# Kernel tuning notes

Hardware: AMD Instinct MI355X
Metric: run time of the kernel (lower is better)

## Reference

```python
"""One inference step of a hybrid streaming encoder (Hymba-style parallel head groups), DEPTH layers.

Trunk: input LayerNorm, then per layer
  combined input projection -> [multi-scale causal pooling group (512 ch) | mLSTM matrix-memory group (4 heads x 128)]
  -> concat -> output projection -> x = LN(alpha*x + mix)   (DeepNorm post-LN)
  -> SwiGLU FFN -> x = LN(alpha*x + ffn)

Inputs:
  x_prompt      (BATCH, SEQ, D_MODEL)          first SEQ frames of BATCH new streams, positions 0..SEQ-1
  x_sample      (DEC_BATCH, DEC_SEQ, D_MODEL)  next frames of DEC_BATCH running streams, positions PAST_LEN..
  state_pool    (DEPTH, DEC_BATCH, POOL_HIST, POOL_WIDTH)          last POOL_HIST pooling-input rows
  state_mlstm_C (DEPTH, DEC_BATCH, MLSTM_HEADS, HEAD_DIM, HEAD_DIM) stabilised matrix memory (key x value)
  state_mlstm_n (DEPTH, DEC_BATCH, MLSTM_HEADS, HEAD_DIM)           stabilised normaliser
  state_mlstm_m (DEPTH, DEC_BATCH, MLSTM_HEADS)                     running-max stabiliser
  followed by the weights.
Returns (y_prompt, y_sample, pool_prompt, C_prompt, n_prompt, m_prompt, pool_sample, C_sample, n_sample, m_sample):
  y_prompt (BATCH, SEQ, D_MODEL); y_sample (DEC_BATCH, DEC_SEQ, D_MODEL);
  pool_* (DEPTH, B, POOL_HIST, POOL_WIDTH); C_* (DEPTH, B, H, HEAD_DIM, HEAD_DIM); n_* (DEPTH, B, H, HEAD_DIM); m_* (DEPTH, B, H)
  with B = BATCH for the prompt group and B = DEC_BATCH for the sample group.
"""
import jax, jax.numpy as jnp
from jax import lax
import numpy as np

D_MODEL = 1024
BATCH = 8
SEQ = 8192
DEPTH = 1
DEC_BATCH = 32
DEC_SEQ = 32
PAST_LEN = 1024

CHUNK = 64
MIX_WIDTH = D_MODEL
POOL_WIDTH = MIX_WIDTH // 2
POOL_WINDOWS = (2, 4, 8, 16)
POOL_GROUPS = len(POOL_WINDOWS)
POOL_GROUP_WIDTH = POOL_WIDTH // POOL_GROUPS
POOL_HIST = max(POOL_WINDOWS) - 1
MLSTM_WIDTH = MIX_WIDTH - POOL_WIDTH
MLSTM_HEADS = 4
HEAD_DIM = MLSTM_WIDTH // MLSTM_HEADS
D_FF = -(-8 * D_MODEL // (3 * 256)) * 256
IN_COLS = POOL_WIDTH + 4 * MLSTM_WIDTH + 2 * MLSTM_HEADS
SPLITS = [int(s) for s in np.cumsum([POOL_WIDTH, MLSTM_WIDTH, MLSTM_WIDTH, MLSTM_WIDTH, MLSTM_WIDTH, MLSTM_HEADS])]
ALPHA = (2.0 * DEPTH) ** 0.25
BETA = (8.0 * DEPTH) ** -0.25
LN_EPS = 1e-5


def layer_norm(x, g, b):
    xf = x.astype(jnp.float32)
    mu = jnp.mean(xf, axis=-1, keepdims=True)
    var = jnp.mean(jnp.square(xf - mu), axis=-1, keepdims=True)
    y = (xf - mu) * lax.rsqrt(var + LN_EPS) * g.astype(jnp.float32) + b.astype(jnp.float32)
    return y.astype(x.dtype)


def pool_mixer(u, hist, pos0, w_pool, pool_scale):
    T = u.shape[1]
    ext = jnp.concatenate([hist.astype(u.dtype), u], axis=1)
    extf = ext.astype(jnp.float32)
    cs = jnp.pad(jnp.cumsum(extf, axis=1), ((0, 0), (1, 0), (0, 0)))
    end = cs[:, POOL_HIST + 1:POOL_HIST + 1 + T]
    idx = pos0 + jnp.arange(T) + 1
    outs = []
    for g, w in enumerate(POOL_WINDOWS):
        ch = slice(g * POOL_GROUP_WIDTH, (g + 1) * POOL_GROUP_WIDTH)
        start = cs[:, POOL_HIST + 1 - w:POOL_HIST + 1 - w + T, ch]
        cnt = jnp.minimum(idx, w).astype(jnp.float32)[None, :, None]
        outs.append((end[..., ch] - start) / cnt - extf[:, POOL_HIST:, ch])
    d = jnp.stack(outs, axis=2)
    p = jnp.einsum('btgc,gcd->btgd', d, w_pool.astype(jnp.float32)).reshape(u.shape)
    p = p * pool_scale.astype(jnp.float32)
    return p.astype(u.dtype), ext[:, -POOL_HIST:]


def mlstm_chunk(carry, inp):
    C, n, m = carry
    q, k, v, ig, logf = inp
    L = q.shape[2]
    b = jnp.cumsum(logf, axis=-1)
    m_t = b + jnp.maximum(m[..., None], lax.cummax(ig - b, axis=2))
    dec = jnp.exp(b + m[..., None] - m_t)
    causal = jnp.tril(jnp.ones((L, L), dtype=bool))
    log_d = b[..., :, None] - b[..., None, :] + ig[..., None, :] - m_t[..., :, None]
    dmat = jnp.exp(jnp.where(causal, log_d, -jnp.inf))
    s = jnp.einsum('bhtd,bhsd->bhts', q, k) * dmat
    num = dec[..., None] * jnp.einsum('bhtk,bhkv->bhtv', q, C) + jnp.einsum('bhts,bhsv->bhtv', s, v)
    den = dec * jnp.einsum('bhtk,bhk->bht', q, n) + jnp.sum(s, axis=-1)
    h = num / jnp.maximum(jnp.abs(den), jnp.exp(-m_t))[..., None]
    m_new = m_t[..., -1]
    w_state = jnp.exp(b[..., -1] + m - m_new)
    w_row = jnp.exp(b[..., -1:] - b + ig - m_new[..., None])
    C_new = w_state[..., None, None] * C + jnp.einsum('bhs,bhsk,bhsv->bhkv', w_row, k, v)
    n_new = w_state[..., None] * n + jnp.einsum('bhs,bhsk->bhk', w_row, k)
    return (C_new, n_new, m_new), h


def mlstm_mixer(q, k, v, o, ig, fg, C0, n0, m0, norm_g):
    B, T, _ = q.shape
    L = min(T, CHUNK)
    nc = T // L
    f32 = jnp.float32

    def heads(a):
        return a.reshape(B, nc, L, MLSTM_HEADS, HEAD_DIM).transpose(1, 0, 3, 2, 4).astype(f32)

    def gates(a):
        return a.reshape(B, nc, L, MLSTM_HEADS).transpose(1, 0, 3, 2).astype(f32)

    xs = (heads(q), heads(k) * (HEAD_DIM ** -0.5), heads(v), gates(ig), jax.nn.log_sigmoid(gates(fg)))
    carry, hs = lax.scan(mlstm_chunk, (C0.astype(f32), n0.astype(f32), m0.astype(f32)), xs)
    h = hs.transpose(1, 0, 3, 2, 4).reshape(B, T, MLSTM_HEADS, HEAD_DIM)
    mu = jnp.mean(h, axis=-1, keepdims=True)
    var = jnp.mean(jnp.square(h - mu), axis=-1, keepdims=True)
    h = ((h - mu) * lax.rsqrt(var + LN_EPS)).reshape(B, T, MLSTM_WIDTH)
    h = h * norm_g.astype(f32) * jax.nn.sigmoid(o.astype(f32))
    return h.astype(q.dtype), carry


def trunk_layer(x, pool_hist, C0, n0, m0, pos0, w_in, b_in, w_pool, pool_scale, mlstm_norm_g, w_out,
                ln1_g, ln1_b, w_gate, w_up, w_down, ln2_g, ln2_b):
    proj = x @ w_in + b_in
    u, q, k, v, o, ig, fg = jnp.split(proj, SPLITS, axis=-1)
    p_out, pool_new = pool_mixer(u, pool_hist, pos0, w_pool, pool_scale)
    m_out, (C, n, m) = mlstm_mixer(q, k, v, o, ig, fg, C0, n0, m0, mlstm_norm_g)
    mix = jnp.concatenate([p_out, m_out], axis=-1) @ w_out
    h = layer_norm(ALPHA * x + mix, ln1_g, ln1_b)
    ff = (jax.nn.silu(h @ w_gate) * (h @ w_up)) @ w_down
    y = layer_norm(ALPHA * h + ff, ln2_g, ln2_b)
    dt = x.dtype
    return y, (pool_new.astype(dt), C.astype(dt), n.astype(dt), m.astype(dt))


def setup_inputs(seed: int = 0) -> dict:
    key = jax.random.key(seed)
    ks = jax.random.split(key, 24)
    f32 = jnp.float32

    def nrm(k, shape, s):
        return jax.random.normal(k, shape, f32) * s

    x_prompt = nrm(ks[0], (BATCH, SEQ, D_MODEL), 1.0)
    x_sample = nrm(ks[1], (DEC_BATCH, DEC_SEQ, D_MODEL), 1.0)
    state_pool = nrm(ks[2], (DEPTH, DEC_BATCH, POOL_HIST, POOL_WIDTH), 1.0)
    state_mlstm_C = nrm(ks[3], (DEPTH, DEC_BATCH, MLSTM_HEADS, HEAD_DIM, HEAD_DIM), 0.3)
    state_mlstm_n = nrm(ks[4], (DEPTH, DEC_BATCH, MLSTM_HEADS, HEAD_DIM), 0.3)
    state_mlstm_m = nrm(ks[5], (DEPTH, DEC_BATCH, MLSTM_HEADS), 1.0)
    ln_in_g = 1.0 + nrm(ks[6], (D_MODEL,), 0.02)
    ln_in_b = nrm(ks[7], (D_MODEL,), 0.01)
    col_scale = jnp.ones((IN_COLS,), f32).at[SPLITS[2]:SPLITS[3]].set(BETA)
    w_in = nrm(ks[8], (DEPTH, D_MODEL, IN_COLS), D_MODEL ** -0.5) * col_scale
    f_bias = jnp.concatenate([jnp.zeros((IN_COLS - MLSTM_HEADS,), f32), jnp.linspace(3.0, 6.0, MLSTM_HEADS)])
    b_in = nrm(ks[9], (DEPTH, IN_COLS), 0.01) + f_bias
    w_pool = nrm(ks[10], (DEPTH, POOL_GROUPS, POOL_GROUP_WIDTH, POOL_GROUP_WIDTH), POOL_GROUP_WIDTH ** -0.5)
    pool_scale = 1.0 + nrm(ks[11], (DEPTH, POOL_WIDTH), 0.02)
    mlstm_norm_g = 1.0 + nrm(ks[12], (DEPTH, MLSTM_WIDTH), 0.02)
    w_out = nrm(ks[13], (DEPTH, MIX_WIDTH, D_MODEL), BETA * MIX_WIDTH ** -0.5)
    ln1_g = 1.0 + nrm(ks[14], (DEPTH, D_MODEL), 0.02)
    ln1_b = nrm(ks[15], (DEPTH, D_MODEL), 0.01)
    w_gate = nrm(ks[16], (DEPTH, D_MODEL, D_FF), D_MODEL ** -0.5)
    w_up = nrm(ks[17], (DEPTH, D_MODEL, D_FF), D_MODEL ** -0.5)
    w_down = nrm(ks[18], (DEPTH, D_FF, D_MODEL), BETA * D_FF ** -0.5)
    ln2_g = 1.0 + nrm(ks[19], (DEPTH, D_MODEL), 0.02)
    ln2_b = nrm(ks[20], (DEPTH, D_MODEL), 0.01)
    return {'x_prompt': x_prompt, 'x_sample': x_sample, 'state_pool': state_pool,
            'state_mlstm_C': state_mlstm_C, 'state_mlstm_n': state_mlstm_n, 'state_mlstm_m': state_mlstm_m,
            'ln_in_g': ln_in_g, 'ln_in_b': ln_in_b, 'w_in': w_in, 'b_in': b_in, 'w_pool': w_pool,
            'pool_scale': pool_scale, 'mlstm_norm_g': mlstm_norm_g, 'w_out': w_out,
            'ln1_g': ln1_g, 'ln1_b': ln1_b, 'w_gate': w_gate, 'w_up': w_up, 'w_down': w_down,
            'ln2_g': ln2_g, 'ln2_b': ln2_b}


def reference(x_prompt, x_sample, state_pool, state_mlstm_C, state_mlstm_n, state_mlstm_m,
              ln_in_g, ln_in_b, w_in, b_in, w_pool, pool_scale, mlstm_norm_g, w_out,
              ln1_g, ln1_b, w_gate, w_up, w_down, ln2_g, ln2_b):
    dt = x_prompt.dtype
    bp = x_prompt.shape[0]
    hp = layer_norm(x_prompt, ln_in_g, ln_in_b)
    hs = layer_norm(x_sample, ln_in_g, ln_in_b)
    zero_pool = jnp.zeros((bp, POOL_HIST, POOL_WIDTH), dt)
    zero_C = jnp.zeros((bp, MLSTM_HEADS, HEAD_DIM, HEAD_DIM), dt)
    zero_n = jnp.zeros((bp, MLSTM_HEADS, HEAD_DIM), dt)
    zero_m = jnp.zeros((bp, MLSTM_HEADS), dt)
    acc_p = [[], [], [], []]
    acc_s = [[], [], [], []]
    for l in range(DEPTH):
        params = (w_in[l], b_in[l], w_pool[l], pool_scale[l], mlstm_norm_g[l], w_out[l],
                  ln1_g[l], ln1_b[l], w_gate[l], w_up[l], w_down[l], ln2_g[l], ln2_b[l])
        hp, st_p = trunk_layer(hp, zero_pool, zero_C, zero_n, zero_m, 0, *params)
        hs, st_s = trunk_layer(hs, state_pool[l], state_mlstm_C[l], state_mlstm_n[l], state_mlstm_m[l],
                               PAST_LEN, *params)
        for a, s in zip(acc_p, st_p):
            a.append(s)
        for a, s in zip(acc_s, st_s):
            a.append(s)
    pool_p, C_p, n_p, m_p = [jnp.stack(a) for a in acc_p]
    pool_s, C_s, n_s, m_s = [jnp.stack(a) for a in acc_s]
    return (hp, hs, pool_p, C_p, n_p, m_p, pool_s, C_s, n_s, m_s)
```

## Files before the change

kernel.hip:

```cpp
#include <hip/hip_runtime.h>
#include <hip/hip_cooperative_groups.h>
#include <cstdio>
namespace cg = cooperative_groups;
namespace pg8 {
#define PG8_LAS __attribute__((address_space(3)))
typedef unsigned short bf16_t;
typedef short bf16x8 __attribute__((ext_vector_type(8)));
typedef float f32x4 __attribute__((ext_vector_type(4)));
typedef unsigned u32x4 __attribute__((ext_vector_type(4)));
constexpr int BM = 256, BK = 64, HALF = 128, HTB = HALF * BK * 2  , STAGE_BYTES = 8 * HTB, NXCD = 8, WGM = 8;

__host__ __device__ __forceinline__ int lds_byte(int r, int c) { const int st = (r >> 4) * 2 + (c >> 5), rr = r & 15, cc = c & 31, ob = rr * 64 + cc * 2; return st * 1024 + (ob ^ (((ob >> 9) & 1) << 5)); }
__host__ __device__ __forceinline__ void stage_rc(int b, int& R, int& C) { const int st = b / 1024, sb = b % 1024, swz = sb ^ (((sb >> 9) & 1) << 5); R = (st >> 1) * 16 + swz / 64; C = (st & 1) * 32 + (swz % 64) / 2; }
__host__ __device__ __forceinline__ int perm32(int rho) { const int n = rho >> 4, i = rho & 15; return 8 * (i >> 2) + 4 * n + (i & 3); }

struct Unit { int pm, pn, kt0, nkt; };
struct Gemm { const bf16_t* A; const bf16_t* Bt; int M, N, K; };
struct StaticOrder {
    int nM, nN, nwg, G, c;
    __host__ __device__ void init(int M, int N, int G_, int c_) { nM = M / BM; nN = N / BM; nwg = nM * nN; G = G_; c = c_; }
    __host__ __device__ bool next(int i, Unit& u) const {
        const long L = (long)i * G + c; if (L >= nwg) return false;
        int wgid = (int)L; { const int q = nwg / NXCD, r = nwg % NXCD, xcd = wgid % NXCD, off = wgid / NXCD; wgid = (xcd < r ? xcd * (q + 1) : r * (q + 1) + (xcd - r) * q) + off; }
        const int nig = WGM * nN, gid = wgid / nig, fm = gid * WGM, gsz = (nM - fm) < WGM ? (nM - fm) : WGM;
        u.pm = fm + ((wgid % nig) % gsz); u.pn = (wgid % nig) / gsz; u.kt0 = 0; u.nkt = 0; return true;
    }
    __device__ __forceinline__ void a_ready(const Unit&) const {}
    __device__ __forceinline__ void done(const Unit&) const {}
};
__device__ __forceinline__ unsigned cvt_pk_bf16(float lo, float hi) { unsigned r; asm volatile("v_cvt_pk_bf16_f32 %0, %1, %2" : "=v"(r) : "v"(lo), "v"(hi)); return r; }
template <class Epi, class Sched>
__device__ __forceinline__ void gemm_phase(PG8_LAS unsigned char* lds, const Gemm g, const Sched& S, const Epi& E) {
    int tid_ = threadIdx.x; asm volatile("" : "+v"(tid_)); const int tid = tid_, wid = __builtin_amdgcn_readfirstlane(tid >> 6), lane = tid & 63, wr = wid >> 2, wc = wid & 3, fr = lane & 15, fq = lane >> 4;
    const int K = g.K;
    unsigned voffA[2], voffB[2];
#pragma unroll
    for (int i = 0; i < 2; ++i) { int R, C; stage_rc(tid * 16 + i * 8192, R, C); const int Rb = Epi::PERM ? ((R & ~31) + perm32(R & 31)) : R;
        voffA[i] = (unsigned)(R * K + C) * 2u; voffB[i] = (unsigned)(Rb * K + C) * 2u; }
    const size_t kstep = (size_t)(BK * 2);
    const size_t hstep = (size_t)HALF * K * 2;
    const size_t tstep = 2 * hstep;
    const unsigned ldsw = (unsigned)wid * 1024u;
    const int aoff = lds_byte(wr * 64 + fr, fq * 8), boff = lds_byte(wc * 32 + fr, fq * 8);
#define PG8_SA(b, h) (((b) * 2 + (h)) * HTB)
#define PG8_SB(b, h) ((4 + (b) * 2 + (h)) * HTB)
#define PG8_STAGE(bufoff, gbase, voff) do { _Pragma("unroll") for (int _i = 0; _i < 2; ++_i) \
        __builtin_amdgcn_global_load_lds((const unsigned*)((const char*)(gbase) + (voff)[_i]), (PG8_LAS unsigned*)(lds + (bufoff) + ldsw + _i * 8192), 16, 0, 0); } while (0)
#define PG8_LDA(dst, b, h) do { _Pragma("unroll") for (int m = 0; m < 4; ++m) _Pragma("unroll") for (int k = 0; k < 2; ++k) dst[m][k] = *(const PG8_LAS bf16x8*)(lds + PG8_SA(b, h) + aoff + m * 2048 + k * 1024); } while (0)
#define PG8_LDB(dst, b, h) do { _Pragma("unroll") for (int n = 0; n < 2; ++n) _Pragma("unroll") for (int k = 0; k < 2; ++k) dst[n][k] = *(const PG8_LAS bf16x8*)(lds + PG8_SB(b, h) + boff + n * 2048 + k * 1024); } while (0)
#define PG8_MMA(ai, bj, At, Bt) do { __builtin_amdgcn_s_setprio(1); _Pragma("unroll") for (int m = 0; m < 4; ++m) _Pragma("unroll") for (int n = 0; n < 2; ++n) _Pragma("unroll") for (int k = 0; k < 2; ++k) \
        acc[ai][bj][m][n] = __builtin_amdgcn_mfma_f32_16x16x32_bf16(Bt[n][k], At[m][k], acc[ai][bj][m][n], 0, 0, 0); __builtin_amdgcn_s_setprio(0); } while (0)
#define PG8_WAIT_V(n) asm volatile("s_waitcnt vmcnt(" #n ")" ::: "memory")
#define PG8_WAIT_L(n) asm volatile("s_waitcnt lgkmcnt(" #n ")" ::: "memory")
#define PG8_BAR __builtin_amdgcn_s_barrier()
#define PG8_SCHED __builtin_amdgcn_sched_barrier(0)
    Unit cur, nxt; int ui = 0;
    if (!S.next(0, cur)) return;
    f32x4 acc[2][2][4][2];
#pragma unroll
    for (int a = 0; a < 2; ++a)
#pragma unroll
        for (int b = 0; b < 2; ++b)
#pragma unroll
            for (int m = 0; m < 4; ++m)
#pragma unroll
                for (int n = 0; n < 2; ++n) acc[a][b][m][n] = (f32x4){0.f, 0.f, 0.f, 0.f};
    bf16x8 At[4][2], B0[2][2], B1[2][2];
    const char* cA = (const char*)g.A + (size_t)cur.pm * tstep + (size_t)cur.kt0 * kstep; const char* cB = (const char*)g.Bt + (size_t)cur.pn * tstep + (size_t)cur.kt0 * kstep;
    S.a_ready(cur);
    PG8_STAGE(PG8_SB(0, 0), cB, voffB); PG8_STAGE(PG8_SA(0, 0), cA, voffA); PG8_STAGE(PG8_SB(0, 1), cB + hstep, voffB); PG8_STAGE(PG8_SA(0, 1), cA + hstep, voffA);
    if (wr == 1) PG8_BAR;
    PG8_WAIT_V(4); PG8_BAR;
    PG8_STAGE(PG8_SB(1, 0), cB + kstep, voffB); PG8_STAGE(PG8_SA(1, 0), cA + kstep, voffA); PG8_STAGE(PG8_SB(1, 1), cB + hstep + kstep, voffB);
    PG8_WAIT_V(6); PG8_BAR;
    for (;;) {
        const bool has_next = S.next(ui + 1, nxt);
        const char* nA = has_next ? (const char*)g.A + (size_t)nxt.pm * tstep + (size_t)nxt.kt0 * kstep : cA; const char* nB = has_next ? (const char*)g.Bt + (size_t)nxt.pn * tstep + (size_t)nxt.kt0 * kstep : cB;
        const int nt = cur.nkt;
        for (int t = 0; t < nt; t += 2) {
            const bool last = (t == nt - 2);
            const char* a1 = cA + (size_t)(t + 1) * kstep;
            const char* a2 = last ? nA : cA + (size_t)(t + 2) * kstep; const char* b2 = last ? nB : cB + (size_t)(t + 2) * kstep;
            const char* a3 = a2 + kstep; const char* b3 = b2 + kstep;
            if (last && has_next) S.a_ready(nxt);
            PG8_LDB(B0, 0, 0); PG8_SCHED; PG8_LDA(At, 0, 0); PG8_STAGE(PG8_SA(1, 1), a1 + hstep, voffA);
            PG8_WAIT_L(8); PG8_BAR; PG8_WAIT_L(0); PG8_MMA(0, 0, At, B0); PG8_BAR; PG8_SCHED;
            PG8_LDB(B1, 0, 1); PG8_STAGE(PG8_SB(0, 0), b2, voffB);
            PG8_BAR; PG8_WAIT_L(0); PG8_MMA(0, 1, At, B1); PG8_BAR;
            PG8_LDA(At, 0, 1); PG8_STAGE(PG8_SA(0, 0), a2, voffA);
            PG8_BAR; PG8_WAIT_L(0); PG8_MMA(1, 0, At, B0); PG8_BAR; PG8_SCHED;
            PG8_STAGE(PG8_SB(0, 1), b2 + hstep, voffB);
            PG8_WAIT_V(6); PG8_BAR; PG8_MMA(1, 1, At, B1); PG8_BAR;
            PG8_LDB(B0, 1, 0); PG8_SCHED; PG8_LDA(At, 1, 0); PG8_STAGE(PG8_SA(0, 1), a2 + hstep, voffA);
            PG8_WAIT_L(8); PG8_BAR; PG8_WAIT_L(0); PG8_MMA(0, 0, At, B0); PG8_BAR; PG8_SCHED;
            PG8_LDB(B1, 1, 1); PG8_STAGE(PG8_SB(1, 0), b3, voffB);
            PG8_BAR; PG8_WAIT_L(0); PG8_MMA(0, 1, At, B1); PG8_BAR;
            PG8_LDA(At, 1, 1); PG8_STAGE(PG8_SA(1, 0), a3, voffA);
            PG8_BAR; PG8_WAIT_L(0); PG8_MMA(1, 0, At, B0); PG8_BAR; PG8_SCHED;
            PG8_STAGE(PG8_SB(1, 1), b3 + hstep, voffB);
            PG8_WAIT_V(6); PG8_BAR; PG8_MMA(1, 1, At, B1); PG8_BAR;
        }
        if constexpr (!Epi::AFTER_DRAIN) { E(acc, cur, wr, wc, fr, fq); S.done(cur); }
        if (!has_next) break;
#pragma unroll
        for (int a = 0; a < 2; ++a)
#pragma unroll
            for (int b = 0; b < 2; ++b)
#pragma unroll
                for (int m = 0; m < 4; ++m)
#pragma unroll
                    for (int n = 0; n < 2; ++n) acc[a][b][m][n] = (f32x4){0.f, 0.f, 0.f, 0.f};
        cur = nxt; cA = nA; cB = nB; ++ui;
    }
    PG8_WAIT_V(0);
    if (wr == 0) PG8_BAR;
    PG8_BAR;
    if constexpr (Epi::AFTER_DRAIN) { E.fused(acc, cur, wr, wc, fr, fq, lds, wid, lane); S.done(cur); }
#undef PG8_SA
#undef PG8_SB
#undef PG8_STAGE
#undef PG8_LDA
#undef PG8_LDB
#undef PG8_MMA
#undef PG8_WAIT_V
// ... 15 lines not shown

constexpr size_t al256(size_t x) { return (x + 255) & ~(size_t)255; }
constexpr size_t WS_BAR = 0;
constexpr size_t WS_WIN = 16384;
constexpr size_t WS_WOUT = WS_WIN + al256((size_t)NPROJ * DM * 2);
constexpr size_t WS_WGU = WS_WOUT + al256((size_t)DM * DM * 2);
constexpr size_t WS_WDN = WS_WGU + al256((size_t)2 * DFF * DM * 2);
constexpr size_t WS_WPOOL = WS_WDN + al256((size_t)DM * DFF * 2);
constexpr size_t WS_BIAS = WS_WPOOL + al256((size_t)4 * 128 * 128 * 2);
constexpr size_t WS_GATES = WS_BIAS + al256((size_t)NPROJ * 4);
constexpr size_t WS_MTAB = WS_GATES + al256((size_t)MT * 8 * 4);
constexpr size_t WS_BTAB = WS_MTAB + al256((size_t)32 * 132 * 4);
constexpr size_t WS_GTAB = WS_BTAB + al256((size_t)32 * 128 * 4);
constexpr size_t WS_DST = WS_GTAB + al256((size_t)MT * 4 * 16);
constexpr size_t WS_DN = WS_DST + al256((size_t)224 * 16384 * 4);
constexpr size_t WS_H0 = WS_DN + al256((size_t)224 * 128 * 4);
constexpr size_t WS_PROJ = WS_H0 + al256((size_t)MT * DM * 2);
constexpr size_t WS_MIX = WS_PROJ + al256((size_t)MT * NPROJ * 2);
constexpr size_t WS_END = WS_MIX + al256((size_t)MT * DM * 2);
constexpr size_t WS_SLAB = WS_END;
constexpr size_t WS_END2 = WS_SLAB + (size_t)11 * 1024 * 1024 * 4;
constexpr size_t WS_R2 = WS_END2;
constexpr size_t WS_END3 = WS_R2 + al256((size_t)MT * DM * 2);
constexpr size_t WS_R1 = WS_PROJ;
constexpr size_t WS_ACT = WS_PROJ;
static_assert((size_t)MT * DFF * 2 <= WS_END - WS_PROJ, "act does not fit");

constexpr size_t O_Y = 0;
constexpr size_t O_POOLP = (size_t)MT * DM;
constexpr size_t O_CP = O_POOLP + (size_t)NB * 15 * 512;
constexpr size_t O_NP = O_CP + (size_t)NB * 4 * 16384;
constexpr size_t O_MP = O_NP + (size_t)NB * 4 * 128;
constexpr size_t O_POOLS = O_MP + (size_t)NB * 4;
constexpr size_t O_CS = O_POOLS + (size_t)DB * 15 * 512;
constexpr size_t O_NS = O_CS + (size_t)DB * 4 * 16384;
constexpr size_t O_MS = O_NS + (size_t)DB * 4 * 128;
constexpr size_t O_END = O_MS + (size_t)DB * 4;

struct Params { const float* in[21]; float* out; unsigned char* ws; };

__device__ __forceinline__ int fresh_tid() { int t = threadIdx.x; asm volatile("" : "+v"(t)); return t; }
__device__ __forceinline__ float bf2f(unsigned x) { return __uint_as_float(x << 16); }
__device__ __forceinline__ float bflo(unsigned w) { return __uint_as_float(w << 16); }
__device__ __forceinline__ float bfhi(unsigned w) { return __uint_as_float(w & 0xffff0000u); }
__device__ __forceinline__ unsigned pk2(float lo, float hi) { return pg8::cvt_pk_bf16(lo, hi); }
__device__ __forceinline__ float wave_sum(float v) {
#pragma unroll
    for (int o = 32; o; o >>= 1) v += __shfl_xor(v, o);
    return v; }
__device__ __forceinline__ float wave_max(float v) {
#pragma unroll
    for (int o = 32; o; o >>= 1) v = fmaxf(v, __shfl_xor(v, o));
    return v; }
__device__ __forceinline__ float scan_sum(float x, int lane) {
#pragma unroll
    for (int o = 1; o < 64; o <<= 1) { const float y = __shfl_up(x, o); if (lane >= o) x += y; }
    return x; }
__device__ __forceinline__ float scan_max(float x, int lane) {
#pragma unroll
    for (int o = 1; o < 64; o <<= 1) { const float y = __shfl_up(x, o); if (lane >= o) x = fmaxf(x, y); }
    return x; }
__device__ __forceinline__ float logsigmoid(float x) { return fminf(x, 0.f) - log1pf(expf(-fabsf(x))); }
__device__ __forceinline__ bf16x8 ldfrag(LAS const unsigned char* base, int row, int strideB, int kbyte) { return *(LAS const bf16x8*)(base + row * strideB + kbyte); }
#define LDS_BARRIER() do { asm volatile("s_waitcnt lgkmcnt(0)" ::: "memory"); __builtin_amdgcn_s_barrier(); asm volatile("" ::: "memory"); } while (0)
#define MFMA16(a, b, c) __builtin_amdgcn_mfma_f32_16x16x32_bf16((a), (b), (c), 0, 0, 0)

#define XB_TMO      128
#define XB_XCNT(j)  (256  + 64 * (j))
// ... 117 lines not shown
        u32x4 bb[2][4][2];
#pragma unroll
        for (int ai = 0; ai < 2; ++ai)
#pragma unroll
            for (int m = 0; m < 4; ++m)
#pragma unroll
                for (int bj = 0; bj < 2; ++bj) bb[ai][m][bj] = *(const u32x4*)(base + (size_t)(row0 + ai * 128 + m * 16) * DM + col0 + bj * 128);
        asm volatile("" ::: "memory");
#pragma unroll
        for (int ai = 0; ai < 2; ++ai)
#pragma unroll
            for (int m = 0; m < 4; ++m) { const size_t off = (size_t)(row0 + ai * 128 + m * 16) * DM + col0;
#pragma unroll
                for (int bj = 0; bj < 2; ++bj) { const u32x4 b = bb[ai][m][bj]; const f32x4 a0 = acc[ai][bj][m][0], a1 = acc[ai][bj][m][1];
                    u32x4 w; w.x = pk2(ALPHA * bflo(b.x) + a0[0], ALPHA * bfhi(b.x) + a0[1]); w.y = pk2(ALPHA * bflo(b.y) + a0[2], ALPHA * bfhi(b.y) + a0[3]);
                    w.z = pk2(ALPHA * bflo(b.z) + a1[0], ALPHA * bfhi(b.z) + a1[1]); w.w = pk2(ALPHA * bflo(b.w) + a1[2], ALPHA * bfhi(b.w) + a1[3]);
                    *(u32x4*)(out + off + bj * 128) = w; } }
    }
};
__device__ __forceinline__ float fsigmoid(float x) { return __builtin_amdgcn_rcpf(1.0f + __expf(-x)); }
__device__ __forceinline__ float swiglu(float g, float u) { return g * u * fsigmoid(g); }
struct EpiSwiglu {
    static constexpr bool PERM = true, AFTER_DRAIN = false;
    bf16_t* O;
    __device__ __forceinline__ void operator()(const f32x4 (&acc)[2][2][4][2], const pg8::Unit& u, int wr, int wc, int fr, int fq) const {
        const int row0 = u.pm * 256 + wr * 64 + fr, col0 = u.pn * 128 + wc * 32 + 8 * fq;
#pragma unroll
        for (int ai = 0; ai < 2; ++ai)
#pragma unroll
            for (int m = 0; m < 4; ++m) { bf16_t* rowp = O + (size_t)(row0 + ai * 128 + m * 16) * DFF + col0;
                const f32x4 g0 = acc[ai][0][m][0], g1 = acc[ai][0][m][1], u0 = acc[ai][1][m][0], u1 = acc[ai][1][m][1];
                u32x4 w; w.x = pk2(swiglu(g0[0], u0[0]), swiglu(g0[1], u0[1])); w.y = pk2(swiglu(g0[2], u0[2]), swiglu(g0[3], u0[3]));
                w.z = pk2(swiglu(g1[0], u1[0]), swiglu(g1[1], u1[1])); w.w = pk2(swiglu(g1[2], u1[2]), swiglu(g1[3], u1[3]));
                *(u32x4*)rowp = w; }
    }
};

constexpr int TR_TILES = 640 + 256 + 704 + 704 + 704 + 16;
struct TileDesc { const float* src; bf16_t* dst; int ld, K, mode, k0, n0; };
__device__ __forceinline__ TileDesc tile_desc(const Params& p, int t) {
    TileDesc d; unsigned char* ws = p.ws;
    if (t < 640) { d.src = p.in[8]; d.ld = INCOLS; d.K = DM; d.mode = 3; d.dst = (bf16_t*)(ws + WS_WIN); }
    else if (t < 896) { t -= 640; d.src = p.in[13]; d.ld = DM; d.K = DM; d.mode = 0; d.dst = (bf16_t*)(ws + WS_WOUT); }
    else if (t < 1600) { t -= 896; d.src = p.in[16]; d.ld = DFF; d.K = DM; d.mode = 1; d.dst = (bf16_t*)(ws + WS_WGU); }
    else if (t < 2304) { t -= 1600; d.src = p.in[17]; d.ld = DFF; d.K = DM; d.mode = 2; d.dst = (bf16_t*)(ws + WS_WGU); }
    else if (t < 3008) { t -= 2304; d.src = p.in[18]; d.ld = DM; d.K = DFF; d.mode = 0; d.dst = (bf16_t*)(ws + WS_WDN); }
    else { t -= 3008; const int g = t >> 2; t &= 3; d.src = p.in[10] + g * 16384; d.ld = 128; d.K = 128; d.mode = 0; d.dst = (bf16_t*)(ws + WS_WPOOL) + g * 16384; }
    const int nkt = d.K >> 6; d.k0 = (t % nkt) * 64; d.n0 = (t / nkt) * 64; return d;
}

__device__ __forceinline__ void phase0(const Params& p, LAS unsigned char* lds) {
    const int tid = fresh_tid(), lane = tid & 63, wave = tid >> 6, G = gridDim.x, bx = blockIdx.x;
    unsigned char* ws = p.ws;
    LAS float* T = (LAS float*)lds;
    {
        const int r = tid >> 3, cs = (tid & 7) * 8;
        int t = bx; float4 a = make_float4(0.f, 0.f, 0.f, 0.f), b = a; TileDesc d = tile_desc(p, t < TR_TILES ? t : 0);
        if (t < TR_TILES) { const float* s = d.src + (size_t)(d.k0 + r) * d.ld + d.n0 + cs; a = *(const float4*)s; b = *(const float4*)(s + 4); }
#pragma unroll 1
        for (; t < TR_TILES; t += G) {
            { LAS float* q = T + r * 65 + cs; q[0] = a.x; q[1] = a.y; q[2] = a.z; q[3] = a.w; q[4] = b.x; q[5] = b.y; q[6] = b.z; q[7] = b.w; }
            const TileDesc dn = tile_desc(p, t + G < TR_TILES ? t + G : 0);
            if (t + G < TR_TILES) { const float* s = dn.src + (size_t)(dn.k0 + r) * dn.ld + dn.n0 + cs; a = *(const float4*)s; b = *(const float4*)(s + 4); }
            LDS_BARRIER();
            { const int n = tid >> 3, ks = (tid & 7) * 8, gn = d.n0 + n; float v[8];
#pragma unroll
              for (int i = 0; i < 8; ++i) v[i] = T[(ks + i) * 65 + n];
              const float sc = (d.mode == 3 && gn >= 1024 && gn < 1536) ? KSCALE : 1.0f;
              const int drow = (d.mode == 1) ? 256 * (gn >> 7) + (gn & 127) : (d.mode == 2) ? 256 * (gn >> 7) + 128 + (gn & 127) : gn;
              u32x4 w; w.x = pk2(v[0] * sc, v[1] * sc); w.y = pk2(v[2] * sc, v[3] * sc); w.z = pk2(v[4] * sc, v[5] * sc); w.w = pk2(v[6] * sc, v[7] * sc);
              *(u32x4*)(d.dst + (size_t)drow * d.K + d.k0 + ks) = w; }
            LDS_BARRIER();
            d = dn;
        }
    }
    { float* bs = (float*)(ws + WS_BIAS); const float* b_in = p.in[9];
      for (int i = bx * 512 + tid; i < NPROJ; i += G * 512) bs[i] = b_in[i] * ((i >= 1024 && i < 1536) ? KSCALE : 1.0f); }
    f32x4 wlo[4][4], whi[4][4];
    { const float* w_in = p.in[8];
#pragma unroll
      for (int i = 0; i < 4; ++i)
#pragma unroll
          for (int e = 0; e < 4; ++e) { const float* wp = w_in + (size_t)(i * 256 + lane * 4 + e) * INCOLS + NPROJ; wlo[i][e] = *(const f32x4*)wp; whi[i][e] = *(const f32x4*)(wp + 4); } }
    const float* lg = p.in[6]; const float* lb = p.in[7]; const float* b_in = p.in[9];
    bf16_t* h0 = (bf16_t*)(ws + WS_H0); float* gates = (float*)(ws + WS_GATES);
    const float gb_perm = lane < 8 ? b_in[NPROJ + (((lane & 1) << 2) | (lane & 2) | ((lane >> 2) & 1))] : 0.f;
    int row = bx * 8 + wave; float4 v[4];
    if (row < MT) { const float* x = row < MP ? p.in[0] + (size_t)row * DM : p.in[1] + (size_t)(row - MP) * DM;
#pragma unroll
        for (int i = 0; i < 4; ++i) v[i] = *(const float4*)(x + i * 256 + lane * 4); }
#pragma unroll 1
    for (; row < MT; row += G * 8) {
        const int nrow = row + G * 8; float4 nv[4];
        if (nrow < MT) { const float* x = nrow < MP ? p.in[0] + (size_t)nrow * DM : p.in[1] + (size_t)(nrow - MP) * DM;
// ... 432 lines not shown
#pragma unroll
                for (int i = 0; i < 2; ++i) *(f32x4*)(p.out + O_NP + chain * 128 + 32 * stb + 16 * i + 4 * l4b) = accN[i]; }
        }
    }
}

template <int S>
__device__ __forceinline__ void ln_load(const bf16_t* src, const float* slab, const bf16_t* hb, int row, int lane, float4 (&v)[4]) {
    if (row >= MP) {
#pragma unroll
        for (int i = 0; i < 4; ++i) { const int c = i * 256 + lane * 4; const u32x2 h2 = *(const u32x2*)(hb + (size_t)row * DM + c);
            const float* sp = slab + (size_t)(row - MP) * DM + c; float4 t[S];
#pragma unroll
            for (int sl = 0; sl < S; ++sl) t[sl] = *(const float4*)(sp + (size_t)sl * (1024 * 1024));
            float4 a = make_float4(ALPHA * bflo(h2.x), ALPHA * bfhi(h2.x), ALPHA * bflo(h2.y), ALPHA * bfhi(h2.y));
#pragma unroll
            for (int sl = 0; sl < S; ++sl) { a.x += t[sl].x; a.y += t[sl].y; a.z += t[sl].z; a.w += t[sl].w; }
            v[i] = a; }
    } else {
#pragma unroll
        for (int i = 0; i < 4; ++i) { const u32x2 r = *(const u32x2*)(src + (size_t)row * DM + i * 256 + lane * 4); v[i] = make_float4(bflo(r.x), bfhi(r.x), bflo(r.y), bfhi(r.y)); } }
}
template <bool TO_BF16, int S>
__device__ __forceinline__ void ln_rows(const bf16_t* src, const float* gam, const float* bet, bf16_t* ob, float* of, const float* slab, const bf16_t* hb) {
    const int tid = fresh_tid(), lane = tid & 63, wave = tid >> 6, stride = gridDim.x * 8;
    int row = blockIdx.x * 8 + wave; float4 v[4];
    if (row < MT) ln_load<S>(src, slab, hb, row, lane, v);
#pragma unroll 1
    for (; row < MT; row += stride) {
        const int nrow = row + stride; float4 nv[4];
        if (nrow < MT) ln_load<S>(src, slab, hb, nrow, lane, nv);
        else {
#pragma unroll
            for (int i = 0; i < 4; ++i) nv[i] = make_float4(0.f, 0.f, 0.f, 0.f); }
        float s = 0.f;
#pragma unroll
        for (int i = 0; i < 4; ++i) s += (v[i].x + v[i].y) + (v[i].z + v[i].w);
        const float mu = wave_sum(s) * (1.0f / DM); float q = 0.f;
#pragma unroll
        for (int i = 0; i < 4; ++i) { v[i].x -= mu; v[i].y -= mu; v[i].z -= mu; v[i].w -= mu; q += (v[i].x * v[i].x + v[i].y * v[i].y) + (v[i].z * v[i].z + v[i].w * v[i].w); }
        const float rstd = rsqrtf(wave_sum(q) * (1.0f / DM) + LN_EPS);
#pragma unroll
        for (int i = 0; i < 4; ++i) { const int c = i * 256 + lane * 4; const float4 gg = *(const float4*)(gam + c), bb = *(const float4*)(bet + c);
            float4 y; y.x = v[i].x * rstd * gg.x + bb.x; y.y = v[i].y * rstd * gg.y + bb.y; y.z = v[i].z * rstd * gg.z + bb.z; y.w = v[i].w * rstd * gg.w + bb.w;
            if (TO_BF16) { u32x2 w; w.x = pk2(y.x, y.y); w.y = pk2(y.z, y.w); *(u32x2*)(ob + (size_t)row * DM + c) = w; }
            else *(float4*)(of + (size_t)row * DM + c) = y; }
#pragma unroll
        for (int i = 0; i < 4; ++i) v[i] = nv[i];
    }
}

__global__ void __launch_bounds__(512) fwd_mega(Params p) {
    extern __shared__ __attribute__((aligned(16))) unsigned char smem[];
    LAS unsigned char* lds = (LAS unsigned char*)smem;
    cg::grid_group grid = cg::this_grid();
    volatile LAS unsigned* stw = (volatile LAS unsigned*)(lds + LDS_XB);
    if (threadIdx.x == 0) { stw[0] = 0u; stw[1] = 0u; }
    __syncthreads();
    const XcdBarrier xbar = xcd_barrier_post((unsigned*)(p.ws + WS_BAR), stw);
    unsigned char* ws = p.ws;
    bf16_t* h0 = (bf16_t*)(ws + WS_H0); bf16_t* proj = (bf16_t*)(ws + WS_PROJ); bf16_t* mix = (bf16_t*)(ws + WS_MIX); bf16_t* act = (bf16_t*)(ws + WS_ACT);
    float* slab = (float*)(ws + WS_SLAB);
    const int G = gridDim.x, bx = blockIdx.x;
#ifndef DBL
#define DBL 0
#endif
    if (DBL & 0x800) { for (int i = 0; i < 10; ++i) xcd_barrier(xbar); }
    if (DBL & 1) { phase0(p, lds); xcd_barrier(xbar); }
    phase0(p, lds);
    grid.sync();
    gate_scan(p, lds);
    for (int rep_ = 0; rep_ < ((DBL & 0x1000) ? 2 : 1); ++rep_)
    { if (rep_) xcd_barrier(xbar); pg8::Gemm g{h0, (const bf16_t*)(ws + WS_WIN), MT, NPROJ, DM}; SplitOrder S; S.init(NPROJ, DM / 64, 1, G, bx);
      EpiBf16B e{proj, NPROJ, (const float*)(ws + WS_BIAS)}; pg8::gemm_phase(lds, g, S, e); }
    xcd_barrier(xbar);
    if (DBL & 4) { phase2(p, lds, 15); xcd_barrier(xbar); }
    if (DBL & 0x200) { phase2(p, lds, 4); xcd_barrier(xbar); }
    if (DBL & 0x400) { phase2(p, lds, 1); xcd_barrier(xbar); }
    phase2(p, lds, 15);
    xcd_barrier(xbar);
    if (DBL & 8) { phase3(p, lds); xcd_barrier(xbar); }
    phase3(p, lds);
    xcd_barrier(xbar);
    for (int rep_ = 0; rep_ < ((DBL & 0x2000) ? 2 : 1); ++rep_)
    { if (rep_) xcd_barrier(xbar); pg8::Gemm g{mix, (const bf16_t*)(ws + WS_WOUT), MT, DM, DM}; SplitOrder S; S.init(DM, DM / 64, 4, G, bx);
      EpiRes e{h0, (bf16_t*)(ws + WS_R1), slab, DM / 64}; pg8::gemm_phase(lds, g, S, e); }
    xcd_barrier(xbar);
    if (DBL & 32) { ln_rows<true, 4>((const bf16_t*)(ws + WS_R1), p.in[14], p.in[15], h0, nullptr, slab, h0); xcd_barrier(xbar); }
    ln_rows<true, 4>((const bf16_t*)(ws + WS_R1), p.in[14], p.in[15], h0, nullptr, slab, h0);
    xcd_barrier(xbar);
    for (int rep_ = 0; rep_ < ((DBL & 0x4000) ? 2 : 1); ++rep_)
    { if (rep_) xcd_barrier(xbar); pg8::Gemm g{h0, (const bf16_t*)(ws + WS_WGU), MT, 2 * DFF, DM}; SplitOrder S; S.init(2 * DFF, DM / 64, 1, G, bx);
      EpiSwiglu e{act}; pg8::gemm_phase(lds, g, S, e); }
    xcd_barrier(xbar);
    for (int rep_ = 0; rep_ < ((DBL & 0x8000) ? 2 : 1); ++rep_)
    { if (rep_) xcd_barrier(xbar); pg8::Gemm g{act, (const bf16_t*)(ws + WS_WDN), MT, DM, DFF}; SplitOrder S; S.init(DM, DFF / 64, 11, G, bx);
      EpiRes e{h0, (bf16_t*)(ws + WS_R2), slab, DFF / 64}; pg8::gemm_phase(lds, g, S, e); }
    xcd_barrier(xbar);
    if (DBL & 0x10000) { ln_rows<false, 11>((const bf16_t*)(ws + WS_R2), p.in[19], p.in[20], nullptr, p.out + O_Y, slab, h0); xcd_barrier(xbar); }
    ln_rows<false, 11>((const bf16_t*)(ws + WS_R2), p.in[19], p.in[20], nullptr, p.out + O_Y, slab, h0);
}

extern "C" void kernel_launch(void* const* d_in, const int* in_sizes, int n_in, void* d_out, int out_size, void* d_ws, size_t ws_size, hipStream_t stream) {
    constexpr size_t kDynLds = LDS_TOTAL;
    static int grid_blocks = 0;
    if (!grid_blocks) {
        if (n_in != 21 || (size_t)out_size != O_END || ws_size < WS_END3) { fprintf(stderr, "kernel_launch: unexpected shapes: n_in %d out %d ws %zu (need %zu)\n", n_in, out_size, ws_size, (size_t)WS_END3); grid_blocks = -1; return; }
        int dev = 0, cus = 0, per_cu = 0;
        hipGetDevice(&dev);
        hipDeviceGetAttribute(&cus, hipDeviceAttributeMultiprocessorCount, dev);
        if (hipFuncSetAttribute((const void*)fwd_mega, hipFuncAttributeMaxDynamicSharedMemorySize, (int)kDynLds) != hipSuccess) { fprintf(stderr, "kernel_launch: hipFuncSetAttribute failed\n"); grid_blocks = -1; return; }
        if (hipOccupancyMaxActiveBlocksPerMultiprocessor(&per_cu, (const void*)fwd_mega, 512, kDynLds) != hipSuccess || per_cu < 1) { fprintf(stderr, "kernel_launch: occupancy query failed (%d)\n", per_cu); grid_blocks = -1; return; }
        if (per_cu > 1) per_cu = 1;
        grid_blocks = cus * per_cu;
    }
    if (grid_blocks < 0) return;
    if (hipMemsetAsync((char*)d_ws + WS_BAR, 0, XCD_BAR_WORDS * 4, stream) != hipSuccess) { fprintf(stderr, "kernel_launch: memset of the barrier words failed\n"); return; }
    Params p{};
    for (int i = 0; i < 21; ++i) p.in[i] = (const float*)d_in[i];
    p.out = (float*)d_out; p.ws = (unsigned char*)d_ws;
    void* args[] = {&p};
    hipError_t e = hipLaunchCooperativeKernel((const void*)fwd_mega, dim3(grid_blocks), dim3(512), args, kDynLds, stream);
    if (e != hipSuccess) fprintf(stderr, "cooperative launch failed: %s (grid %d)\n", hipGetErrorString(e), grid_blocks);
// ... 2 lines not shown
```

Measured before the change: 2.016 ms.

## Run the gate/up FFN GEMM in FP8 with scaled MFMA instructions

Weight preparation now writes the gate/up weights as FP8 (scaled by a fixed factor), and the post-mix LayerNorm also emits an FP8 copy of the activations. The gate/up GEMM then runs with the f8f6f4 scaled MFMA over half the bytes per K step, and the SwiGLU epilogue undoes the weight scale. This roughly halves the memory and LDS traffic and raises MFMA throughput for the largest GEMM, at the cost of FP8 quantization error in the FFN input and weights, plus an extra activation write in LayerNorm.

```diff
diff --git a/kernel.hip b/kernel.hip
--- a/kernel.hip
+++ b/kernel.hip
@@ -8,6 +8,8 @@
 typedef short bf16x8 __attribute__((ext_vector_type(8)));
 typedef float f32x4 __attribute__((ext_vector_type(4)));
 typedef unsigned u32x4 __attribute__((ext_vector_type(4)));
+typedef int i32x4 __attribute__((ext_vector_type(4)));
+typedef int i32x8 __attribute__((ext_vector_type(8)));
 constexpr int BM = 256, BK = 64, HALF = 128, HTB = HALF * BK * 2  , STAGE_BYTES = 8 * HTB, NXCD = 8, WGM = 8;
 
 __host__ __device__ __forceinline__ int lds_byte(int r, int c) { const int st = (r >> 4) * 2 + (c >> 5), rr = r & 15, cc = c & 31, ob = rr * 64 + cc * 2; return st * 1024 + (ob ^ (((ob >> 9) & 1) << 5)); }
@@ -29,7 +31,7 @@
     __device__ __forceinline__ void done(const Unit&) const {}
 };
 __device__ __forceinline__ unsigned cvt_pk_bf16(float lo, float hi) { unsigned r; asm volatile("v_cvt_pk_bf16_f32 %0, %1, %2" : "=v"(r) : "v"(lo), "v"(hi)); return r; }
-template <class Epi, class Sched>
+template <class Epi, class Sched, bool FP8 = false>
 __device__ __forceinline__ void gemm_phase(PG8_LAS unsigned char* lds, const Gemm g, const Sched& S, const Epi& E) {
     int tid_ = threadIdx.x; asm volatile("" : "+v"(tid_)); const int tid = tid_, wid = __builtin_amdgcn_readfirstlane(tid >> 6), lane = tid & 63, wr = wid >> 2, wc = wid & 3, fr = lane & 15, fq = lane >> 4;
     const int K = g.K;
@@ -41,15 +43,21 @@
     const size_t hstep = (size_t)HALF * K * 2;
     const size_t tstep = 2 * hstep;
     const unsigned ldsw = (unsigned)wid * 1024u;
-    const int aoff = lds_byte(wr * 64 + fr, fq * 8), boff = lds_byte(wc * 32 + fr, fq * 8);
+    const int aoff = FP8 ? lds_byte(wr * 64 + fr, fq * 16) : lds_byte(wr * 64 + fr, fq * 8), boff = FP8 ? lds_byte(wc * 32 + fr, fq * 16) : lds_byte(wc * 32 + fr, fq * 8);
 #define PG8_SA(b, h) (((b) * 2 + (h)) * HTB)
 #define PG8_SB(b, h) ((4 + (b) * 2 + (h)) * HTB)
 #define PG8_STAGE(bufoff, gbase, voff) do { _Pragma("unroll") for (int _i = 0; _i < 2; ++_i) \
         __builtin_amdgcn_global_load_lds((const unsigned*)((const char*)(gbase) + (voff)[_i]), (PG8_LAS unsigned*)(lds + (bufoff) + ldsw + _i * 8192), 16, 0, 0); } while (0)
-#define PG8_LDA(dst, b, h) do { _Pragma("unroll") for (int m = 0; m < 4; ++m) _Pragma("unroll") for (int k = 0; k < 2; ++k) dst[m][k] = *(const PG8_LAS bf16x8*)(lds + PG8_SA(b, h) + aoff + m * 2048 + k * 1024); } while (0)
-#define PG8_LDB(dst, b, h) do { _Pragma("unroll") for (int n = 0; n < 2; ++n) _Pragma("unroll") for (int k = 0; k < 2; ++k) dst[n][k] = *(const PG8_LAS bf16x8*)(lds + PG8_SB(b, h) + boff + n * 2048 + k * 1024); } while (0)
-#define PG8_MMA(ai, bj, At, Bt) do { __builtin_amdgcn_s_setprio(1); _Pragma("unroll") for (int m = 0; m < 4; ++m) _Pragma("unroll") for (int n = 0; n < 2; ++n) _Pragma("unroll") for (int k = 0; k < 2; ++k) \
-        acc[ai][bj][m][n] = __builtin_amdgcn_mfma_f32_16x16x32_bf16(Bt[n][k], At[m][k], acc[ai][bj][m][n], 0, 0, 0); __builtin_amdgcn_s_setprio(0); } while (0)
+#define PG8_LDA(dst, dst8, b, h) do { if constexpr (FP8) { _Pragma("unroll") for (int m = 0; m < 4; ++m) { dst8[m].lo = *(const PG8_LAS i32x4*)(lds + PG8_SA(b, h) + aoff + m * 2048); dst8[m].hi = *(const PG8_LAS i32x4*)(lds + PG8_SA(b, h) + aoff + m * 2048 + 16); } } \
+    else { _Pragma("unroll") for (int m = 0; m < 4; ++m) _Pragma("unroll") for (int k = 0; k < 2; ++k) dst[m][k] = *(const PG8_LAS bf16x8*)(lds + PG8_SA(b, h) + aoff + m * 2048 + k * 1024); } } while (0)
+#define PG8_LDB(dst, dst8, b, h) do { if constexpr (FP8) { _Pragma("unroll") for (int n = 0; n < 2; ++n) { dst8[n].lo = *(const PG8_LAS i32x4*)(lds + PG8_SB(b, h) + boff + n * 2048); dst8[n].hi = *(const PG8_LAS i32x4*)(lds + PG8_SB(b, h) + boff + n * 2048 + 16); } } \
+    else { _Pragma("unroll") for (int n = 0; n < 2; ++n) _Pragma("unroll") for (int k = 0; k < 2; ++k) dst[n][k] = *(const PG8_LAS bf16x8*)(lds + PG8_SB(b, h) + boff + n * 2048 + k * 1024); } } while (0)
+#define PG8_MMA(ai, bj, At, Bt, At8, Bt8) do { __builtin_amdgcn_s_setprio(1); \
+    if constexpr (FP8) { _Pragma("unroll") for (int m = 0; m < 4; ++m) _Pragma("unroll") for (int n = 0; n < 2; ++n) \
+        asm volatile("v_mfma_scale_f32_16x16x128_f8f6f4 %0, %1, %2, %0, %3, %3 op_sel_hi:[0,0,0]" : "+v"(acc[ai][bj][m][n]) : "v"(Bt8[n]), "v"(At8[m]), "v"(sc1_)); } \
+    else { _Pragma("unroll") for (int m = 0; m < 4; ++m) _Pragma("unroll") for (int n = 0; n < 2; ++n) _Pragma("unroll") for (int k = 0; k < 2; ++k) \
+        acc[ai][bj][m][n] = __builtin_amdgcn_mfma_f32_16x16x32_bf16(Bt[n][k], At[m][k], acc[ai][bj][m][n], 0, 0, 0); } \
+    __builtin_amdgcn_s_setprio(0); } while (0)
 #define PG8_WAIT_V(n) asm volatile("s_waitcnt vmcnt(" #n ")" ::: "memory")
 #define PG8_WAIT_L(n) asm volatile("s_waitcnt lgkmcnt(" #n ")" ::: "memory")
 #define PG8_BAR __builtin_amdgcn_s_barrier()
@@ -65,7 +73,7 @@
             for (int m = 0; m < 4; ++m)
 #pragma unroll
                 for (int n = 0; n < 2; ++n) acc[a][b][m][n] = (f32x4){0.f, 0.f, 0.f, 0.f};
-    bf16x8 At[4][2], B0[2][2], B1[2][2];
+    bf16x8 At[4][2], B0[2][2], B1[2][2]; i32x8 At8[4], B08[2], B18[2]; const int sc1_ = 0x7f7f7f7f;
     const char* cA = (const char*)g.A + (size_t)cur.pm * tstep + (size_t)cur.kt0 * kstep; const char* cB = (const char*)g.Bt + (size_t)cur.pn * tstep + (size_t)cur.kt0 * kstep;
     S.a_ready(cur);
     PG8_STAGE(PG8_SB(0, 0), cB, voffB); PG8_STAGE(PG8_SA(0, 0), cA, voffA); PG8_STAGE(PG8_SB(0, 1), cB + hstep, voffB); PG8_STAGE(PG8_SA(0, 1), cA + hstep, voffA);
@@ -83,23 +91,24 @@
             const char* a2 = last ? nA : cA + (size_t)(t + 2) * kstep; const char* b2 = last ? nB : cB + (size_t)(t + 2) * kstep;
             const char* a3 = a2 + kstep; const char* b3 = b2 + kstep;
             if (last && has_next) S.a_ready(nxt);
-            PG8_LDB(B0, 0, 0); PG8_SCHED; PG8_LDA(At, 0, 0); PG8_STAGE(PG8_SA(1, 1), a1 + hstep, voffA);
-            PG8_WAIT_L(8); PG8_BAR; PG8_WAIT_L(0); PG8_MMA(0, 0, At, B0); PG8_BAR; PG8_SCHED;
-            PG8_LDB(B1, 0, 1); PG8_STAGE(PG8_SB(0, 0), b2, voffB);
-            PG8_BAR; PG8_WAIT_L(0); PG8_MMA(0, 1, At, B1); PG8_BAR;
-            PG8_LDA(At, 0, 1); PG8_STAGE(PG8_SA(0, 0), a2, voffA);
-            PG8_BAR; PG8_WAIT_L(0); PG8_MMA(1, 0, At, B0); PG8_BAR; PG8_SCHED;
+            PG8_LDB(B0, B08, 0, 0); PG8_SCHED; PG8_LDA(At, At8, 0, 0); PG8_STAGE(PG8_SA(1, 1), a1 + hstep, voffA);
+            PG8_WAIT_L(8); PG8_BAR; PG8_WAIT_L(0); PG8_MMA(0, 0, At, B0, At8, B08); PG8_BAR; PG8_SCHED;
+            PG8_LDB(B1, B18, 0, 1); PG8_STAGE(PG8_SB(0, 0), b2, voffB);
+            PG8_BAR; PG8_WAIT_L(0); PG8_MMA(0, 1, At, B1, At8, B18); PG8_BAR;
+            PG8_LDA(At, At8, 0, 1); PG8_STAGE(PG8_SA(0, 0), a2, voffA);
+            PG8_BAR; PG8_WAIT_L(0); PG8_MMA(1, 0, At, B0, At8, B08); PG8_BAR; PG8_SCHED;
             PG8_STAGE(PG8_SB(0, 1), b2 + hstep, voffB);
-            PG8_WAIT_V(6); PG8_BAR; PG8_MMA(1, 1, At, B1); PG8_BAR;
-            PG8_LDB(B0, 1, 0); PG8_SCHED; PG8_LDA(At, 1, 0); PG8_STAGE(PG8_SA(0, 1), a2 + hstep, voffA);
-            PG8_WAIT_L(8); PG8_BAR; PG8_WAIT_L(0); PG8_MMA(0, 0, At, B0); PG8_BAR; PG8_SCHED;
-            PG8_LDB(B1, 1, 1); PG8_STAGE(PG8_SB(1, 0), b3, voffB);
-            PG8_BAR; PG8_WAIT_L(0); PG8_MMA(0, 1, At, B1); PG8_BAR;
-            PG8_LDA(At, 1, 1); PG8_STAGE(PG8_SA(1, 0), a3, voffA);
-            PG8_BAR; PG8_WAIT_L(0); PG8_MMA(1, 0, At, B0); PG8_BAR; PG8_SCHED;
+            PG8_WAIT_V(6); PG8_BAR; PG8_MMA(1, 1, At, B1, At8, B18); PG8_BAR;
+            PG8_LDB(B0, B08, 1, 0); PG8_SCHED; PG8_LDA(At, At8, 1, 0); PG8_STAGE(PG8_SA(0, 1), a2 + hstep, voffA);
+            PG8_WAIT_L(8); PG8_BAR; PG8_WAIT_L(0); PG8_MMA(0, 0, At, B0, At8, B08); PG8_BAR; PG8_SCHED;
+            PG8_LDB(B1, B18, 1, 1); PG8_STAGE(PG8_SB(1, 0), b3, voffB);
+            PG8_BAR; PG8_WAIT_L(0); PG8_MMA(0, 1, At, B1, At8, B18); PG8_BAR;
+            PG8_LDA(At, At8, 1, 1); PG8_STAGE(PG8_SA(1, 0), a3, voffA);
+            PG8_BAR; PG8_WAIT_L(0); PG8_MMA(1, 0, At, B0, At8, B08); PG8_BAR; PG8_SCHED;
             PG8_STAGE(PG8_SB(1, 1), b3 + hstep, voffB);
-            PG8_WAIT_V(6); PG8_BAR; PG8_MMA(1, 1, At, B1); PG8_BAR;
-        }
+            PG8_WAIT_V(6); PG8_BAR; PG8_MMA(1, 1, At, B1, At8, B18); PG8_BAR;
+        }
+        if constexpr (FP8) { asm volatile("s_nop 15\n\ts_nop 15" ::: "memory"); }
         if constexpr (!Epi::AFTER_DRAIN) { E(acc, cur, wr, wc, fr, fq); S.done(cur); }
         if (!has_next) break;
 #pragma unroll
@@ -161,9 +170,12 @@
 constexpr size_t WS_END2 = WS_SLAB + (size_t)11 * 1024 * 1024 * 4;
 constexpr size_t WS_R2 = WS_END2;
 constexpr size_t WS_END3 = WS_R2 + al256((size_t)MT * DM * 2);
+constexpr size_t WS_H8 = WS_MIX + ((size_t)64 << 20);
+constexpr float W8_SCALE = 32.0f;
 constexpr size_t WS_R1 = WS_PROJ;
 constexpr size_t WS_ACT = WS_PROJ;
 static_assert((size_t)MT * DFF * 2 <= WS_END - WS_PROJ, "act does not fit");
+static_assert(WS_PROJ + (size_t)MT * DFF * 2 <= WS_MIX + ((size_t)64 << 20) && WS_MIX + ((size_t)64 << 20) + (size_t)MT * DM <= WS_END, "h8 placement");
 
 constexpr size_t O_Y = 0;
 constexpr size_t O_POOLP = (size_t)MT * DM;
@@ -183,6 +195,7 @@
 __device__ __forceinline__ float bflo(unsigned w) { return __uint_as_float(w << 16); }
 __device__ __forceinline__ float bfhi(unsigned w) { return __uint_as_float(w & 0xffff0000u); }
 __device__ __forceinline__ unsigned pk2(float lo, float hi) { return pg8::cvt_pk_bf16(lo, hi); }
+__device__ __forceinline__ unsigned pk4_fp8(float a, float b, float c, float d) { int r = __builtin_amdgcn_cvt_pk_fp8_f32(a, b, 0, false); r = __builtin_amdgcn_cvt_pk_fp8_f32(c, d, r, true); return (unsigned)r; }
 __device__ __forceinline__ float wave_sum(float v) {
 #pragma unroll
     for (int o = 32; o; o >>= 1) v += __shfl_xor(v, o);
@@ -346,14 +359,14 @@
 __device__ __forceinline__ float swiglu(float g, float u) { return g * u * fsigmoid(g); }
 struct EpiSwiglu {
     static constexpr bool PERM = true, AFTER_DRAIN = false;
-    bf16_t* O;
+    bf16_t* O; float sc;
     __device__ __forceinline__ void operator()(const f32x4 (&acc)[2][2][4][2], const pg8::Unit& u, int wr, int wc, int fr, int fq) const {
         const int row0 = u.pm * 256 + wr * 64 + fr, col0 = u.pn * 128 + wc * 32 + 8 * fq;
 #pragma unroll
         for (int ai = 0; ai < 2; ++ai)
 #pragma unroll
             for (int m = 0; m < 4; ++m) { bf16_t* rowp = O + (size_t)(row0 + ai * 128 + m * 16) * DFF + col0;
-                const f32x4 g0 = acc[ai][0][m][0], g1 = acc[ai][0][m][1], u0 = acc[ai][1][m][0], u1 = acc[ai][1][m][1];
+                const f32x4 g0 = acc[ai][0][m][0] * sc, g1 = acc[ai][0][m][1] * sc, u0 = acc[ai][1][m][0] * sc, u1 = acc[ai][1][m][1] * sc;
                 u32x4 w; w.x = pk2(swiglu(g0[0], u0[0]), swiglu(g0[1], u0[1])); w.y = pk2(swiglu(g0[2], u0[2]), swiglu(g0[3], u0[3]));
                 w.z = pk2(swiglu(g1[0], u1[0]), swiglu(g1[1], u1[1])); w.w = pk2(swiglu(g1[2], u1[2]), swiglu(g1[3], u1[3]));
                 *(u32x4*)rowp = w; }
@@ -392,8 +405,11 @@
               for (int i = 0; i < 8; ++i) v[i] = T[(ks + i) * 65 + n];
               const float sc = (d.mode == 3 && gn >= 1024 && gn < 1536) ? KSCALE : 1.0f;
               const int drow = (d.mode == 1) ? 256 * (gn >> 7) + (gn & 127) : (d.mode == 2) ? 256 * (gn >> 7) + 128 + (gn & 127) : gn;
-              u32x4 w; w.x = pk2(v[0] * sc, v[1] * sc); w.y = pk2(v[2] * sc, v[3] * sc); w.z = pk2(v[4] * sc, v[5] * sc); w.w = pk2(v[6] * sc, v[7] * sc);
-              *(u32x4*)(d.dst + (size_t)drow * d.K + d.k0 + ks) = w; }
+              if (d.mode == 1 || d.mode == 2) {
+                  u32x2 w8; w8.x = pk4_fp8(v[0] * W8_SCALE, v[1] * W8_SCALE, v[2] * W8_SCALE, v[3] * W8_SCALE); w8.y = pk4_fp8(v[4] * W8_SCALE, v[5] * W8_SCALE, v[6] * W8_SCALE, v[7] * W8_SCALE);
+                  *(u32x2*)((unsigned char*)d.dst + (size_t)drow * d.K + d.k0 + ks) = w8; }
+              else { u32x4 w; w.x = pk2(v[0] * sc, v[1] * sc); w.y = pk2(v[2] * sc, v[3] * sc); w.z = pk2(v[4] * sc, v[5] * sc); w.w = pk2(v[6] * sc, v[7] * sc);
+                  *(u32x4*)(d.dst + (size_t)drow * d.K + d.k0 + ks) = w; } }
             LDS_BARRIER();
             d = dn;
         }
@@ -872,7 +888,7 @@
         for (int i = 0; i < 4; ++i) { const u32x2 r = *(const u32x2*)(src + (size_t)row * DM + i * 256 + lane * 4); v[i] = make_float4(bflo(r.x), bfhi(r.x), bflo(r.y), bfhi(r.y)); } }
 }
 template <bool TO_BF16, int S>
-__device__ __forceinline__ void ln_rows(const bf16_t* src, const float* gam, const float* bet, bf16_t* ob, float* of, const float* slab, const bf16_t* hb) {
+__device__ __forceinline__ void ln_rows(const bf16_t* src, const float* gam, const float* bet, bf16_t* ob, float* of, const float* slab, const bf16_t* hb, unsigned char* o8) {
     const int tid = fresh_tid(), lane = tid & 63, wave = tid >> 6, stride = gridDim.x * 8;
     int row = blockIdx.x * 8 + wave; float4 v[4];
     if (row < MT) ln_load<S>(src, slab, hb, row, lane, v);
@@ -893,7 +909,7 @@
 #pragma unroll
         for (int i = 0; i < 4; ++i) { const int c = i * 256 + lane * 4; const float4 gg = *(const float4*)(gam + c), bb = *(const float4*)(bet + c);
             float4 y; y.x = v[i].x * rstd * gg.x + bb.x; y.y = v[i].y * rstd * gg.y + bb.y; y.z = v[i].z * rstd * gg.z + bb.z; y.w = v[i].w * rstd * gg.w + bb.w;
-            if (TO_BF16) { u32x2 w; w.x = pk2(y.x, y.y); w.y = pk2(y.z, y.w); *(u32x2*)(ob + (size_t)row * DM + c) = w; }
+            if (TO_BF16) { u32x2 w; w.x = pk2(y.x, y.y); w.y = pk2(y.z, y.w); *(u32x2*)(ob + (size_t)row * DM + c) = w; *(unsigned*)(o8 + (size_t)row * DM + c) = pk4_fp8(y.x, y.y, y.z, y.w); }
             else *(float4*)(of + (size_t)row * DM + c) = y; }
 #pragma unroll
         for (int i = 0; i < 4; ++i) v[i] = nv[i];
@@ -936,19 +952,23 @@
     { if (rep_) xcd_barrier(xbar); pg8::Gemm g{mix, (const bf16_t*)(ws + WS_WOUT), MT, DM, DM}; SplitOrder S; S.init(DM, DM / 64, 4, G, bx);
       EpiRes e{h0, (bf16_t*)(ws + WS_R1), slab, DM / 64}; pg8::gemm_phase(lds, g, S, e); }
     xcd_barrier(xbar);
-    if (DBL & 32) { ln_rows<true, 4>((const bf16_t*)(ws + WS_R1), p.in[14], p.in[15], h0, nullptr, slab, h0); xcd_barrier(xbar); }
-    ln_rows<true, 4>((const bf16_t*)(ws + WS_R1), p.in[14], p.in[15], h0, nullptr, slab, h0);
+    if (DBL & 32) { ln_rows<true, 4>((const bf16_t*)(ws + WS_R1), p.in[14], p.in[15], h0, nullptr, slab, h0, ws + WS_H8); xcd_barrier(xbar); }
+    ln_rows<true, 4>((const bf16_t*)(ws + WS_R1), p.in[14], p.in[15], h0, nullptr, slab, h0, ws + WS_H8);
     xcd_barrier(xbar);
     for (int rep_ = 0; rep_ < ((DBL & 0x4000) ? 2 : 1); ++rep_)
-    { if (rep_) xcd_barrier(xbar); pg8::Gemm g{h0, (const bf16_t*)(ws + WS_WGU), MT, 2 * DFF, DM}; SplitOrder S; S.init(2 * DFF, DM / 64, 1, G, bx);
-      EpiSwiglu e{act}; pg8::gemm_phase(lds, g, S, e); }
+    { if (rep_) xcd_barrier(xbar);
+#ifdef STAGGER
+      if (bx & 1) { for (int q = 0; q < STAGGER; ++q) __builtin_amdgcn_s_sleep(127); }
+#endif
+      pg8::Gemm g{(const bf16_t*)(ws + WS_H8), (const bf16_t*)(ws + WS_WGU), MT, 2 * DFF, DM / 2}; SplitOrder S; S.init(2 * DFF, DM / 128, 1, G, bx);
+      EpiSwiglu e{act, 1.0f / W8_SCALE}; pg8::gemm_phase<EpiSwiglu, SplitOrder, true>(lds, g, S, e); }
     xcd_barrier(xbar);
     for (int rep_ = 0; rep_ < ((DBL & 0x8000) ? 2 : 1); ++rep_)
     { if (rep_) xcd_barrier(xbar); pg8::Gemm g{act, (const bf16_t*)(ws + WS_WDN), MT, DM, DFF}; SplitOrder S; S.init(DM, DFF / 64, 11, G, bx);
       EpiRes e{h0, (bf16_t*)(ws + WS_R2), slab, DFF / 64}; pg8::gemm_phase(lds, g, S, e); }
     xcd_barrier(xbar);
-    if (DBL & 0x10000) { ln_rows<false, 11>((const bf16_t*)(ws + WS_R2), p.in[19], p.in[20], nullptr, p.out + O_Y, slab, h0); xcd_barrier(xbar); }
-    ln_rows<false, 11>((const bf16_t*)(ws + WS_R2), p.in[19], p.in[20], nullptr, p.out + O_Y, slab, h0);
+    if (DBL & 0x10000) { ln_rows<false, 11>((const bf16_t*)(ws + WS_R2), p.in[19], p.in[20], nullptr, p.out + O_Y, slab, h0, nullptr); xcd_barrier(xbar); }
+    ln_rows<false, 11>((const bf16_t*)(ws + WS_R2), p.in[19], p.in[20], nullptr, p.out + O_Y, slab, h0, nullptr);
 }
 
 extern "C" void kernel_launch(void* const* d_in, const int* in_sizes, int n_in, void* d_out, int out_size, void* d_ws, size_t ws_size, hipStream_t stream) {
```

Measured after the change: 1.785 ms. 1.13x faster.
